# Performance work log

Hardware: AMD Instinct MI355X
Metric: run time of the kernel (lower is better)

The kernel has to match this reference:

```python
"""Bidirectional hybrid encoder trunk: DEPTH post-norm (DeepNorm) layers.

Each layer:
  z = x @ w_in  (single combined input projection, columns partitioned into
      [attention q | k | v | RG-LRU input | RG-LRU gelu gate | merge gate attn | merge gate rnn])
  branch A: banded-block sliding-window GQA (|i-j| <= 128) with partial rotary
            (first quarter of head dims, theta 5e5) and a learned per-head sink logit
  branch B: bidirectional RG-LRU (Griffin recurrent block): per-direction short
            width-4 depthwise conv (causal forward / anti-causal backward) and
            per-direction RG-LRU, directions summed, times gelu gate branch
  merge   : m = sigmoid(g_a) * (A @ w_proj_attn) + sigmoid(g_r) * (B @ w_proj_rnn)
  x <- LN(alpha * x + m @ w_out)
  channel mixer: GeGLU MLP with centred width-3 depthwise conv on the gate branch
  per-layer embedding: sigmoid(x @ w_ple_gate) * (p[i] @ w_ple)
  x <- LN(alpha * x + ffn(x) + ple)

Inputs: x (BATCH, SEQ, D_MODEL), p (DEPTH, BATCH, SEQ, 256), weights stacked over DEPTH.
Output: (BATCH, SEQ, D_MODEL).
"""
import jax, jax.numpy as jnp
from jax import lax
import numpy as np

D_MODEL = 1024
BATCH = 8
SEQ = 2048
DEPTH = 4

N_HEADS = 8
N_KV_HEADS = 2
HEAD_DIM = 128
Q_GROUP = N_HEADS // N_KV_HEADS
WINDOW = 128
BLOCK = 128
ROPE_THETA = 500000.0
ROPE_DIM = HEAD_DIM // 4
D_RNN = D_MODEL
N_RNN_BLOCKS = 4
RNN_BLOCK_W = D_RNN // N_RNN_BLOCKS
RNN_CONV_W = 4
RG_C = 8.0
D_FF = 3 * D_MODEL
FFN_CONV_W = 3
D_PLE = 256
LN_EPS = 1e-5
DN_ALPHA = (2 * DEPTH) ** 0.25
DN_BETA = (8 * DEPTH) ** -0.25

Q_WIDTH = N_HEADS * HEAD_DIM
KV_WIDTH = N_KV_HEADS * HEAD_DIM
IN_SIZES = (Q_WIDTH, KV_WIDTH, KV_WIDTH, D_RNN, D_RNN, D_MODEL, D_MODEL)
D_IN = sum(IN_SIZES)


def layer_norm(x, g, b):
    xf = x.astype(jnp.float32)
    mu = jnp.mean(xf, axis=-1, keepdims=True)
    var = jnp.mean(jnp.square(xf - mu), axis=-1, keepdims=True)
    y = (xf - mu) * lax.rsqrt(var + LN_EPS) * g.astype(jnp.float32) + b.astype(jnp.float32)
    return y.astype(x.dtype)


def rope_tables(seq_len, dtype):
    pos = jnp.arange(seq_len, dtype=jnp.float32)
    inv = ROPE_THETA ** (-jnp.arange(0, ROPE_DIM, 2, dtype=jnp.float32) / ROPE_DIM)
    ang = pos[:, None] * inv[None, :]
    return jnp.cos(ang).astype(dtype), jnp.sin(ang).astype(dtype)


def partial_rope(x, cos, sin):
    half = ROPE_DIM // 2
    x1, x2, rest = x[..., :half], x[..., half:ROPE_DIM], x[..., ROPE_DIM:]
    c = cos[None, :, None, :]
    s = sin[None, :, None, :]
    return jnp.concatenate([x1 * c - x2 * s, x2 * c + x1 * s, rest], axis=-1)


def band_blocks(t):
    bsz, s = t.shape[:2]
    nb = s // BLOCK
    tp = jnp.pad(t, ((0, 0), (BLOCK, BLOCK), (0, 0), (0, 0)))
    tb = tp.reshape(bsz, nb + 2, BLOCK, *t.shape[2:])
    return jnp.concatenate([tb[:, :-2], tb[:, 1:-1], tb[:, 2:]], axis=2)


def local_attention(q, k, v, sink):
    bsz, s = q.shape[:2]
    nb = s // BLOCK
    qb = q.reshape(bsz, nb, BLOCK, N_KV_HEADS, Q_GROUP, HEAD_DIM)
    kb = band_blocks(k)
    vb = band_blocks(v)
    logits = jnp.einsum('bnqhgd,bnkhd->bnhgqk', qb, kb,
                        preferred_element_type=jnp.float32) * (HEAD_DIM ** -0.5)
    qi = jnp.arange(BLOCK)[:, None]
    kj = jnp.arange(3 * BLOCK)[None, :]
    band = jnp.abs(kj - BLOCK - qi) <= WINDOW
    kpos = jnp.arange(nb)[:, None] * BLOCK - BLOCK + jnp.arange(3 * BLOCK)[None, :]
    in_range = (kpos >= 0) & (kpos < s)
    valid = band[None] & in_range[:, None, :]
    logits = jnp.where(valid[None, :, None, None], logits, -1e30)
    sink_col = jnp.broadcast_to(
        sink.astype(jnp.float32).reshape(1, 1, N_KV_HEADS, Q_GROUP, 1, 1),
        logits.shape[:-1] + (1,))
    probs = jax.nn.softmax(jnp.concatenate([logits, sink_col], axis=-1), axis=-1)[..., :-1]
    out = jnp.einsum('bnhgqk,bnkhd->bnqhgd', probs.astype(v.dtype), vb)
    return out.reshape(bsz, s, Q_WIDTH)


def directional_conv(x, w, b, reverse):
    kw = w.shape[0]
    s = x.shape[1]
    if reverse:
        xp = jnp.pad(x, ((0, 0), (0, kw - 1), (0, 0)))
        y = sum(w[k] * xp[:, k:k + s] for k in range(kw))
    else:
        xp = jnp.pad(x, ((0, 0), (kw - 1, 0), (0, 0)))
        y = sum(w[k] * xp[:, kw - 1 - k:kw - 1 - k + s] for k in range(kw))
    return y + b


def centred_conv(x, w, b):
    kw = w.shape[0]
    s = x.shape[1]
    pad = (kw - 1) // 2
    xp = jnp.pad(x, ((0, 0), (pad, pad), (0, 0)))
    return sum(w[k] * xp[:, k:k + s] for k in range(kw)) + b


def rg_lru(x, w_a, b_a, w_x, b_x, lam, reverse):
    bsz, s, c = x.shape
    xb = x.reshape(bsz, s, N_RNN_BLOCKS, RNN_BLOCK_W)
    gate_a = jax.nn.sigmoid(jnp.einsum('bsnc,ncd->bsnd', xb, w_a).reshape(bsz, s, c) + b_a)
    gate_x = jax.nn.sigmoid(jnp.einsum('bsnc,ncd->bsnd', xb, w_x).reshape(bsz, s, c) + b_x)
    log_a = -RG_C * gate_a.astype(jnp.float32) * jax.nn.softplus(-lam.astype(jnp.float32))
    a = jnp.exp(log_a)
    mult = jnp.sqrt(-jnp.expm1(2.0 * log_a))
    start = jnp.arange(s) == (s - 1 if reverse else 0)
    mult = jnp.where(start[None, :, None], 1.0, mult)
    u = x.astype(jnp.float32) * gate_x.astype(jnp.float32) * mult

    def combine(left, right):
        a_l, b_l = left
        a_r, b_r = right
        return a_l * a_r, a_r * b_l + b_r

    _, h = lax.associative_scan(combine, (a, u), reverse=reverse, axis=1)
    return h.astype(x.dtype)


def setup_inputs(seed: int = 0) -> dict:
    key = jax.random.key(seed)
    ks = jax.random.split(key, 32)
    f32 = jnp.float32
    L = DEPTH

    def nrm(k, shape, scale):
        return jax.random.normal(k, shape, f32) * scale

    rad = jax.random.uniform(ks[10], (L, 2, D_RNN), f32, 0.9, 0.999)
    return {
        "x": jax.random.normal(ks[0], (BATCH, SEQ, D_MODEL), f32),
        "p": jax.random.normal(ks[1], (DEPTH, BATCH, SEQ, D_PLE), f32),
        "ln_in_g": 1.0 + nrm(ks[2], (D_MODEL,), 0.02),
        "ln_in_b": nrm(ks[3], (D_MODEL,), 0.02),
        "w_in": nrm(ks[4], (L, D_MODEL, D_IN), D_MODEL ** -0.5),
        "attn_sink": nrm(ks[5], (L, N_HEADS), 0.5),
        "rnn_conv_w": nrm(ks[6], (L, 2, RNN_CONV_W, D_RNN), RNN_CONV_W ** -0.5),
        "rnn_conv_b": nrm(ks[7], (L, 2, D_RNN), 0.02),
        "rg_w_a": nrm(ks[8], (L, 2, N_RNN_BLOCKS, RNN_BLOCK_W, RNN_BLOCK_W), RNN_BLOCK_W ** -0.5),
        "rg_b_a": nrm(ks[9], (L, 2, D_RNN), 0.02),
        "rg_w_x": nrm(ks[11], (L, 2, N_RNN_BLOCKS, RNN_BLOCK_W, RNN_BLOCK_W), RNN_BLOCK_W ** -0.5),
        "rg_b_x": nrm(ks[12], (L, 2, D_RNN), 0.02),
        "rg_lambda": jnp.log(rad) - jnp.log1p(-rad),
        "w_proj_attn": nrm(ks[13], (L, Q_WIDTH, D_MODEL), Q_WIDTH ** -0.5),
        "w_proj_rnn": nrm(ks[14], (L, D_RNN, D_MODEL), D_RNN ** -0.5),
        "w_out": nrm(ks[15], (L, D_MODEL, D_MODEL), DN_BETA * D_MODEL ** -0.5),
        "ln1_g": 1.0 + nrm(ks[16], (L, D_MODEL), 0.02),
        "ln1_b": nrm(ks[17], (L, D_MODEL), 0.02),
        "w_up": nrm(ks[18], (L, D_MODEL, 2 * D_FF), D_MODEL ** -0.5),
        "ffn_conv_w": nrm(ks[19], (L, FFN_CONV_W, D_FF), FFN_CONV_W ** -0.5),
        "ffn_conv_b": nrm(ks[20], (L, D_FF), 0.02),
        "w_down": nrm(ks[21], (L, D_FF, D_MODEL), DN_BETA * D_FF ** -0.5),
        "w_ple": nrm(ks[22], (L, D_PLE, D_MODEL), DN_BETA * D_PLE ** -0.5),
        "w_ple_gate": nrm(ks[23], (L, D_MODEL, D_MODEL), D_MODEL ** -0.5),
        "ln2_g": 1.0 + nrm(ks[24], (L, D_MODEL), 0.02),
        "ln2_b": nrm(ks[25], (L, D_MODEL), 0.02),
    }


def reference(x, p, ln_in_g, ln_in_b, w_in, attn_sink, rnn_conv_w, rnn_conv_b,
              rg_w_a, rg_b_a, rg_w_x, rg_b_x, rg_lambda, w_proj_attn, w_proj_rnn,
              w_out, ln1_g, ln1_b, w_up, ffn_conv_w, ffn_conv_b, w_down,
              w_ple, w_ple_gate, ln2_g, ln2_b):
    bsz, s, _ = x.shape
    cos, sin = rope_tables(s, x.dtype)
    split_points = np.cumsum(IN_SIZES)[:-1].tolist()
    h = layer_norm(x, ln_in_g, ln_in_b)
    for i in range(DEPTH):
        z = h @ w_in[i]
        q, k, v, xr, yr, ga, gr = jnp.split(z, split_points, axis=-1)
        q = partial_rope(q.reshape(bsz, s, N_HEADS, HEAD_DIM), cos, sin)
        k = partial_rope(k.reshape(bsz, s, N_KV_HEADS, HEAD_DIM), cos, sin)
        v = v.reshape(bsz, s, N_KV_HEADS, HEAD_DIM)
        attn = local_attention(q, k, v, attn_sink[i])

        xf = directional_conv(xr, rnn_conv_w[i, 0], rnn_conv_b[i, 0], False)
        xb = directional_conv(xr, rnn_conv_w[i, 1], rnn_conv_b[i, 1], True)
        hr = (rg_lru(xf, rg_w_a[i, 0], rg_b_a[i, 0], rg_w_x[i, 0], rg_b_x[i, 0], rg_lambda[i, 0], False)
              + rg_lru(xb, rg_w_a[i, 1], rg_b_a[i, 1], rg_w_x[i, 1], rg_b_x[i, 1], rg_lambda[i, 1], True))
        rnn = hr * jax.nn.gelu(yr)

        merged = (jax.nn.sigmoid(ga) * (attn @ w_proj_attn[i])
                  + jax.nn.sigmoid(gr) * (rnn @ w_proj_rnn[i]))
        h = layer_norm(DN_ALPHA * h + merged @ w_out[i], ln1_g[i], ln1_b[i])

        gate, val = jnp.split(h @ w_up[i], 2, axis=-1)
        gate = centred_conv(gate, ffn_conv_w[i], ffn_conv_b[i])
        ffn = (jax.nn.gelu(gate) * val) @ w_down[i]
        ple = jax.nn.sigmoid(h @ w_ple_gate[i]) * (p[i] @ w_ple[i])
        h = layer_norm(DN_ALPHA * h + ffn + ple, ln2_g[i], ln2_b[i])
    return h
```

## Files before the change

kernel.hip:

```cpp
#include <hip/hip_runtime.h>
#include <hip/hip_cooperative_groups.h>
#include <cstdio>
#include <cstdint>
namespace cg = cooperative_groups;

#define LAS __attribute__((address_space(3)))
#define DI __device__ __forceinline__
typedef unsigned short bf16;
typedef short bf16x8 __attribute__((ext_vector_type(8)));
typedef float f32x4 __attribute__((ext_vector_type(4)));
typedef float f32x16 __attribute__((ext_vector_type(16)));
typedef unsigned u32x4 __attribute__((ext_vector_type(4)));
typedef unsigned u32x2 __attribute__((ext_vector_type(2)));
typedef __bf16 bf16x2_t __attribute__((ext_vector_type(2)));
typedef float f32x2_t __attribute__((ext_vector_type(2)));

constexpr int BATCH = 8, SEQ = 2048, D = 1024, DEPTH = 4, M = BATCH * SEQ;
constexpr int NH = 8, NKV = 2, HD = 128, DIN = 5632, DFF = 3072, DPLE = 256;
constexpr float LN_EPS = 1e-5f;
constexpr float DN_ALPHA = 1.6817928305074290f;
constexpr float LOG2E = 1.4426950408889634f;
constexpr float QSCALE = 0.08838834764831845f * LOG2E;

constexpr size_t MiB = 1u << 20;
// ... 29 lines not shown
#pragma unroll
    for (int o = 1; o < 64; o <<= 1) v += shx(v, o, lane);
    return v;
}
DI int get_tid(int wid_s) { int l; asm volatile("v_mbcnt_lo_u32_b32 %0, -1, 0\n\tv_mbcnt_hi_u32_b32 %0, -1, %0" : "=v"(l)); return wid_s * 64 + l; }
#define LDS_WAIT() asm volatile("s_waitcnt lgkmcnt(0)" ::: "memory")

namespace pg8 {
constexpr int BM = 256, BK = 64, HALF = 128, HTB = HALF * BK * 2, NXCD = 8, WGM = 8;
DI int lds_byte(int r, int c) { const int st = (r >> 4) * 2 + (c >> 5), rr = r & 15, cc = c & 31, ob = rr * 64 + cc * 2; return st * 1024 + (ob ^ (((ob >> 9) & 1) << 5)); }
DI void stage_rc(int b, int& R, int& C) { const int st = b / 1024, sb = b % 1024, swz = sb ^ (((sb >> 9) & 1) << 5); R = (st >> 1) * 16 + swz / 64; C = (st & 1) * 32 + (swz % 64) / 2; }
DI int perm32(int rho) { const int n = rho >> 4, i = rho & 15; return 8 * (i >> 2) + 4 * n + (i & 3); }
struct Unit { int pm, pn, g; };

struct TileOrder {
    int nM, nN, nwg, G, c; const char* Ab; const char* Bb; size_t atile, btile;
    DI void init(int Mr, int N, int G_, int c_, const void* A, int lda, const void* Bt, int K) { nM = Mr / BM; nN = N / BM; nwg = nM * nN; G = G_; c = c_; Ab = (const char*)A; Bb = (const char*)Bt; atile = (size_t)BM * lda * 2; btile = (size_t)BM * K * 2; }
    DI bool next(int i, Unit& u) const {
        const int L = i * G + c; if (L >= nwg) return false;
        int wgid = L; { const int q = nwg / NXCD, r = nwg % NXCD, xcd = wgid % NXCD, off = wgid / NXCD; wgid = (xcd < r ? xcd * (q + 1) : r * (q + 1) + (xcd - r) * q) + off; }
        const int nig = WGM * nN, gid = wgid / nig, fm = gid * WGM, gsz = (nM - fm) < WGM ? (nM - fm) : WGM;
        u.pm = fm + ((wgid % nig) % gsz); u.pn = (wgid % nig) / gsz; u.g = 0; return true;
    }
    DI const char* A(const Unit& u) const { return Ab + (size_t)u.pm * atile; }
    DI const char* B(const Unit& u) const { return Bb + (size_t)u.pn * btile; }
};
struct GateOrder {
    int G, c; const char* Ab; const char* Bb;
    DI bool next(int i, Unit& u) const {
        const int L = i * G + c; if (L >= 1024) return false;
        const int id = (L & 7) * 128 + (L >> 3); u.g = id >> 7; u.pm = (id & 127) >> 1; u.pn = id & 1; return true;
    }
    DI const char* A(const Unit& u) const { const int dir = u.g >> 2, blk = u.g & 3; return Ab + (((size_t)dir * M + (size_t)u.pm * 256) * 1024 + blk * 256) * 2; }
    DI const char* B(const Unit& u) const { return Bb + ((size_t)u.g * 512 + u.pn * 256) * 256 * 2; }
};

template <class Epi, class Sched>
DI void gemm_phase(LAS unsigned char* lds, const int wid_s, const int K, const int lda, const Sched& S, const Epi& E) {
    int tid_ = get_tid(wid_s);
    const int tid = tid_, wid = __builtin_amdgcn_readfirstlane(tid >> 6), lane = tid & 63, wr = wid >> 2, wc = wid & 3, fr = lane & 15, fq = lane >> 4;
    const int nt = K / BK;
    unsigned voffA[2], voffB[2];
#pragma unroll
    for (int i = 0; i < 2; ++i) { int R, C; stage_rc(tid * 16 + i * 8192, R, C); const int Rb = (R & ~31) + perm32(R & 31);
        voffA[i] = (unsigned)(R * lda + C) * 2u; voffB[i] = (unsigned)(Rb * K + C) * 2u; }
    const size_t kstep = (size_t)(BK * 2);
    const size_t hstepA = (size_t)HALF * lda * 2, hstepB = (size_t)HALF * K * 2;
    const unsigned ldsw = (unsigned)wid * 1024u;
    const int aoff = lds_byte(wr * 64 + fr, fq * 8), boff = lds_byte(wc * 32 + fr, fq * 8);
#define PG8_SA(b, h) (((b) * 2 + (h)) * HTB)
#define PG8_SB(b, h) ((4 + (b) * 2 + (h)) * HTB)
#define PG8_STAGE(bufoff, gbase, voff) do { _Pragma("unroll") for (int _i = 0; _i < 2; ++_i) \
        __builtin_amdgcn_global_load_lds((const unsigned*)((const char*)(gbase) + (voff)[_i]), (LAS unsigned*)(lds + (bufoff) + ldsw + _i * 8192), 16, 0, 0); } while (0)
#define PG8_LDA(dst, b, h) do { _Pragma("unroll") for (int m = 0; m < 4; ++m) _Pragma("unroll") for (int k = 0; k < 2; ++k) dst[m][k] = *(const LAS bf16x8*)(lds + PG8_SA(b, h) + aoff + m * 2048 + k * 1024); } while (0)
#define PG8_LDB(dst, b, h) do { _Pragma("unroll") for (int n = 0; n < 2; ++n) _Pragma("unroll") for (int k = 0; k < 2; ++k) dst[n][k] = *(const LAS bf16x8*)(lds + PG8_SB(b, h) + boff + n * 2048 + k * 1024); } while (0)
#define PG8_MMA(ai, bj, At, Bt) do { __builtin_amdgcn_s_setprio(1); _Pragma("unroll") for (int m = 0; m < 4; ++m) _Pragma("unroll") for (int n = 0; n < 2; ++n) _Pragma("unroll") for (int k = 0; k < 2; ++k) \
        acc[ai][bj][m][n] = __builtin_amdgcn_mfma_f32_16x16x32_bf16(Bt[n][k], At[m][k], acc[ai][bj][m][n], 0, 0, 0); __builtin_amdgcn_s_setprio(0); } while (0)
#define PG8_WAIT_V(n) asm volatile("s_waitcnt vmcnt(" #n ")" ::: "memory")
#define PG8_WAIT_L(n) asm volatile("s_waitcnt lgkmcnt(" #n ")" ::: "memory")
#define PG8_BAR __builtin_amdgcn_s_barrier()
#define PG8_SCHED __builtin_amdgcn_sched_barrier(0)
    PG8_SCHED;
    Unit cur, nxt; int ui = 0;
    if (!S.next(0, cur)) return;
    f32x4 acc[2][2][4][2];
#pragma unroll
    for (int a = 0; a < 2; ++a)
#pragma unroll
        for (int b = 0; b < 2; ++b)
#pragma unroll
            for (int m = 0; m < 4; ++m)
#pragma unroll
                for (int n = 0; n < 2; ++n) acc[a][b][m][n] = (f32x4){0.f, 0.f, 0.f, 0.f};
    bf16x8 At[4][2], B0[2][2], B1[2][2];
    const char* cA = S.A(cur); const char* cB = S.B(cur);
    PG8_STAGE(PG8_SB(0, 0), cB, voffB); PG8_STAGE(PG8_SB(0, 1), cB + hstepB, voffB); PG8_STAGE(PG8_SA(0, 0), cA, voffA); PG8_STAGE(PG8_SA(0, 1), cA + hstepA, voffA);
    if (wr == 1) PG8_BAR;
    PG8_WAIT_V(2); PG8_BAR;
    PG8_STAGE(PG8_SB(1, 0), cB + kstep, voffB); PG8_STAGE(PG8_SA(1, 0), cA + kstep, voffA); PG8_STAGE(PG8_SB(1, 1), cB + hstepB + kstep, voffB);
    PG8_WAIT_V(6); PG8_BAR;
    for (;;) {
        const bool has_next = S.next(ui + 1, nxt);
        const char* nA = has_next ? S.A(nxt) : cA; const char* nB = has_next ? S.B(nxt) : cB;
        for (int t = 0; t < nt; t += 2) {
            const bool last = (t == nt - 2);
            const char* a1 = cA + (size_t)(t + 1) * kstep;
            const char* a2 = last ? nA : cA + (size_t)(t + 2) * kstep; const char* b2 = last ? nB : cB + (size_t)(t + 2) * kstep;
            const char* a3 = a2 + kstep; const char* b3 = b2 + kstep;
            PG8_LDB(B0, 0, 0); PG8_LDB(B1, 0, 1); PG8_SCHED; PG8_LDA(At, 0, 0); PG8_STAGE(PG8_SA(1, 1), a1 + hstepA, voffA);
            PG8_WAIT_V(8); PG8_WAIT_L(0); PG8_BAR; PG8_MMA(0, 0, At, B0); PG8_MMA(0, 1, At, B1); PG8_BAR; PG8_SCHED;
            PG8_LDA(At, 0, 1); PG8_STAGE(PG8_SB(0, 0), b2, voffB); PG8_STAGE(PG8_SB(0, 1), b2 + hstepB, voffB); PG8_STAGE(PG8_SA(0, 0), a2, voffA);
            PG8_WAIT_V(8); PG8_WAIT_L(0); PG8_BAR; PG8_MMA(1, 0, At, B0); PG8_MMA(1, 1, At, B1); PG8_BAR; PG8_SCHED;
            PG8_LDB(B0, 1, 0); PG8_LDB(B1, 1, 1); PG8_SCHED; PG8_LDA(At, 1, 0); PG8_STAGE(PG8_SA(0, 1), a2 + hstepA, voffA);
            PG8_WAIT_V(8); PG8_WAIT_L(0); PG8_BAR; PG8_MMA(0, 0, At, B0); PG8_MMA(0, 1, At, B1); PG8_BAR; PG8_SCHED;
            PG8_LDA(At, 1, 1); PG8_STAGE(PG8_SB(1, 0), b3, voffB); PG8_STAGE(PG8_SB(1, 1), b3 + hstepB, voffB); PG8_STAGE(PG8_SA(1, 0), a3, voffA);
            PG8_WAIT_V(8); PG8_WAIT_L(0); PG8_BAR; PG8_MMA(1, 0, At, B0); PG8_MMA(1, 1, At, B1); PG8_BAR; PG8_SCHED;
        }
        if (wr == 0) PG8_BAR;
        if constexpr (!Epi::AFTER_DRAIN) E(acc, cur, wr, wc, fr, fq);
        if (!has_next) break;
#pragma unroll
        for (int a = 0; a < 2; ++a)
#pragma unroll
            for (int b = 0; b < 2; ++b)
#pragma unroll
                for (int m = 0; m < 4; ++m)
#pragma unroll
                    for (int n = 0; n < 2; ++n) acc[a][b][m][n] = (f32x4){0.f, 0.f, 0.f, 0.f};
        cur = nxt; cA = nA; cB = nB; ++ui;
        if (wr == 1) PG8_BAR;
    }
    PG8_WAIT_V(0);
    PG8_BAR;
    PG8_SCHED;
    if constexpr (Epi::AFTER_DRAIN) E.fused(acc, cur, wr, wc, fr, fq, lds, tid);
#undef PG8_SA
#undef PG8_SB
#undef PG8_STAGE
#undef PG8_LDA
#undef PG8_LDB
#undef PG8_MMA
#undef PG8_WAIT_V
#undef PG8_WAIT_L
#undef PG8_BAR
#undef PG8_SCHED
}
}
using pg8::Unit;
typedef f32x4 AccT[2][2][4][2];
#define EPI_ARGS const f32x4 (&acc)[2][2][4][2], const Unit& u, int wr, int wc, int fr, int fq
#define EPI_FOR_ROWS _Pragma("unroll") for (int ai = 0; ai < 2; ++ai) _Pragma("unroll") for (int m = 0; m < 4; ++m)
#define EPI_ROW (u.pm * 256 + ai * 128 + wr * 64 + m * 16 + fr)
#define EPI_V8(bj) { acc[ai][bj][m][0][0], acc[ai][bj][m][0][1], acc[ai][bj][m][0][2], acc[ai][bj][m][0][3], acc[ai][bj][m][1][0], acc[ai][bj][m][1][1], acc[ai][bj][m][1][2], acc[ai][bj][m][1][3] }

struct EpiIn {
    static constexpr bool AFTER_DRAIN = false;
    bf16* Z; const float* rope;
    DI void operator()(EPI_ARGS) const {
        const int pn = u.pn; size_t base; int ldc, colt, mode;
        if (pn < 4) { base = Z_Q; ldc = 1024; colt = pn * 256; mode = 0; }
        else if (pn == 4) { base = Z_K; ldc = 256; colt = 0; mode = 0; }
        else if (pn == 5) { base = Z_V; ldc = 256; colt = 0; mode = 1; }
        else { const int arr = (pn - 6) >> 2; base = (size_t)M * (1536 + 1024 * arr); ldc = 1024; colt = ((pn - 6) & 3) * 256; mode = arr <= 1 ? 1 : 3; }
        const float qs = pn < 4 ? QSCALE : 1.f;
        const bool rope_w = (mode == 0) && (wc == 0);
        EPI_FOR_ROWS {
            const int row = EPI_ROW;
            bf16* rowp = Z + base + (size_t)row * ldc + colt + wc * 32 + 8 * fq;
            f32x4 cs[4];
            if (rope_w) { const f32x4* rp = (const f32x4*)(rope + ((row & (SEQ - 1)) * 16 + 8 * (fq & 1)) * 2);
#pragma unroll
                for (int i = 0; i < 4; ++i) cs[i] = rp[i]; }
#pragma unroll
            for (int bj = 0; bj < 2; ++bj) {
                float v[8] = EPI_V8(bj);
                if (mode == 0) {
                    if (rope_w) {
#pragma unroll
                        for (int e = 0; e < 8; ++e) { const float pr = shx(v[e], 32, fq * 16 + fr); const float cc = cs[e >> 1][(e & 1) * 2], ss = cs[e >> 1][(e & 1) * 2 + 1];
                            v[e] = v[e] * cc + (fq < 2 ? -pr * ss : pr * ss); }
                    }
#pragma unroll
                    for (int e = 0; e < 8; ++e) v[e] *= qs;
                } else if (mode == 2) {
#pragma unroll
                    for (int e = 0; e < 8; ++e) v[e] = gelu_t(v[e]);
                } else if (mode == 3) {
#pragma unroll
                    for (int e = 0; e < 8; ++e) v[e] = sigm(v[e]);
                }
                *(u32x4*)(rowp + bj * 128) = pack8(v);
            }
        }
    }
};
struct EpiGate {
    static constexpr bool AFTER_DRAIN = false;
    const bf16* XFB; bf16* LA; bf16* U; const float* b_a; const float* b_x; const float* lam;
    DI void operator()(EPI_ARGS) const {
        const int dir = u.g >> 2, blk = u.g & 3;
        const int ch0 = blk * 256 + u.pn * 128 + wc * 32 + 8 * fq;
        float ba[8], bx[8], cl[8];
#pragma unroll
        for (int e = 0; e < 8; ++e) { ba[e] = -LOG2E * b_a[dir * 1024 + ch0 + e]; bx[e] = -LOG2E * b_x[dir * 1024 + ch0 + e];
            const float l = lam[dir * 1024 + ch0 + e]; cl[e] = -8.f * __builtin_amdgcn_logf(1.f + __builtin_amdgcn_exp2f(-LOG2E * l)); }
        u32x4 xw[2][4];
        EPI_FOR_ROWS xw[ai][m] = *(const u32x4*)(XFB + ((size_t)dir * M + EPI_ROW) * 1024 + ch0);
        EPI_FOR_ROWS {
            const int row = EPI_ROW;
            const size_t off = ((size_t)dir * M + row) * 1024 + ch0;
            float x[8]; unpack8(xw[ai][m], x);
            const float va[8] = EPI_V8(0); const float vx[8] = EPI_V8(1);
            float la[8], uu[8];
#pragma unroll
            for (int e = 0; e < 8; ++e) {
                const float ea = 1.f + __builtin_amdgcn_exp2f(fminf(-LOG2E * va[e] + ba[e], 60.f)), ex = 1.f + __builtin_amdgcn_exp2f(fminf(-LOG2E * vx[e] + bx[e], 60.f));
                const float r = __builtin_amdgcn_rcpf(ea * ex);
                la[e] = (r * ex) * cl[e]; uu[e] = x[e] * (r * ea); }
            *(u32x4*)(LA + off) = pack8(la); *(u32x4*)(U + off) = pack8(uu);
            __builtin_amdgcn_sched_barrier(0);
        }
    }
};
enum { EP_PA = 0, EP_PR, EP_PLE1, EP_PLE2 };
template <int MODE> struct EpiX {
    static constexpr bool AFTER_DRAIN = false;
    float* F;
    float* TR;
    const bf16* S;
    bf16* O;
    struct RowIn { f32x4 t[2][2]; f32x4 r[2][2]; u32x4 s[2]; };
    DI void load(RowIn& in, size_t off0) const {
#pragma unroll
        for (int bj = 0; bj < 2; ++bj) { const size_t off = off0 + bj * 128;
            if constexpr (MODE == EP_PA || MODE == EP_PR) in.s[bj] = *(const u32x4*)(S + off);
            if constexpr (MODE == EP_PR || MODE == EP_PLE2) { in.t[bj][0] = *(const f32x4*)(F + off); in.t[bj][1] = *(const f32x4*)(F + off + 4); }
            if constexpr (MODE == EP_PLE2) { in.r[bj][0] = *(const f32x4*)(TR + off); in.r[bj][1] = *(const f32x4*)(TR + off + 4); } }
    }
    DI void operator()(EPI_ARGS) const {
        const size_t base = (size_t)(u.pm * 256 + wr * 64 + fr) * 1024 + u.pn * 256 + wc * 32 + 8 * fq;
        RowIn buf[2];
        if constexpr (MODE != EP_PLE1) load(buf[0], base);
#pragma unroll
        for (int it = 0; it < 8; ++it) {
            const int ai = it >> 2, m = it & 3;
            const size_t off0 = base + (size_t)(ai * 128 + m * 16) * 1024;
            if constexpr (MODE != EP_PLE1) { if (it + 1 < 8) load(buf[(it + 1) & 1], base + (size_t)(((it + 1) >> 2) * 128 + ((it + 1) & 3) * 16) * 1024); }
            const RowIn& in = buf[it & 1];
#pragma unroll
            for (int bj = 0; bj < 2; ++bj) {
                const size_t off = off0 + bj * 128;
                float v[8] = EPI_V8(bj);
                if constexpr (MODE == EP_PA) { float sg[8]; unpack8(in.s[bj], sg);
                    *(f32x4*)(F + off) = (f32x4){v[0] * sg[0], v[1] * sg[1], v[2] * sg[2], v[3] * sg[3]}; *(f32x4*)(F + off + 4) = (f32x4){v[4] * sg[4], v[5] * sg[5], v[6] * sg[6], v[7] * sg[7]}; }
                if constexpr (MODE == EP_PR) { float sg[8]; unpack8(in.s[bj], sg); const f32x4 t0 = in.t[bj][0], t1 = in.t[bj][1];
                    float r[8] = {t0[0] + v[0] * sg[0], t0[1] + v[1] * sg[1], t0[2] + v[2] * sg[2], t0[3] + v[3] * sg[3], t1[0] + v[4] * sg[4], t1[1] + v[5] * sg[5], t1[2] + v[6] * sg[6], t1[3] + v[7] * sg[7]};
                    *(u32x4*)(O + off) = pack8(r); }
                if constexpr (MODE == EP_PLE1) { *(f32x4*)(F + off) = (f32x4){v[0], v[1], v[2], v[3]}; *(f32x4*)(F + off + 4) = (f32x4){v[4], v[5], v[6], v[7]}; }
                if constexpr (MODE == EP_PLE2) { const f32x4 p0 = in.t[bj][0], p1 = in.t[bj][1], t0 = in.r[bj][0], t1 = in.r[bj][1];
                    *(f32x4*)(TR + off) = (f32x4){DN_ALPHA * t0[0] + sigm(v[0]) * p0[0], DN_ALPHA * t0[1] + sigm(v[1]) * p0[1], DN_ALPHA * t0[2] + sigm(v[2]) * p0[2], DN_ALPHA * t0[3] + sigm(v[3]) * p0[3]};
                    *(f32x4*)(TR + off + 4) = (f32x4){DN_ALPHA * t1[0] + sigm(v[4]) * p1[0], DN_ALPHA * t1[1] + sigm(v[5]) * p1[1], DN_ALPHA * t1[2] + sigm(v[6]) * p1[2], DN_ALPHA * t1[3] + sigm(v[7]) * p1[3]}; }
            }
            if constexpr (MODE != EP_PLE1) __builtin_amdgcn_sched_barrier(0);
        }
    }
};
struct EpiLn {
    static constexpr bool AFTER_DRAIN = true;
    float* trunk; bf16* HB; const float* g; const float* bt; unsigned long long* X; unsigned* cnt; float scale;
    DI void operator()(EPI_ARGS) const {}
    DI void fused(f32x4 (&acc)[2][2][4][2], const Unit& u, int wr, int wc, int fr, int fq, LAS unsigned char* lds, int tid) const {
        LAS f32x2_t* P = (LAS f32x2_t*)lds;
        LAS f32x2_t* Sst = (LAS f32x2_t*)(lds + 8192);
        const int lane = fq * 16 + fr;
        const int col0 = u.pn * 256 + wc * 32 + 8 * fq;
        const float* tbase = trunk + (size_t)(u.pm * 256 + wr * 64 + fr) * 1024 + col0;
        f32x4 tb[2][2][2];
#pragma unroll
        for (int bj = 0; bj < 2; ++bj)
#pragma unroll
            for (int n = 0; n < 2; ++n) tb[0][bj][n] = *(const f32x4*)(tbase + bj * 128 + 4 * n);
#pragma unroll
        for (int it = 0; it < 8; ++it) {
            const int ai = it >> 2, m = it & 3; float s1 = 0.f, s2 = 0.f;
            if (it + 1 < 8) { const float* tp = tbase + (size_t)(((it + 1) >> 2) * 128 + ((it + 1) & 3) * 16) * 1024;
#pragma unroll
                for (int bj = 0; bj < 2; ++bj)
#pragma unroll
                    for (int n = 0; n < 2; ++n) tb[(it + 1) & 1][bj][n] = *(const f32x4*)(tp + bj * 128 + 4 * n); }
#pragma unroll
            for (int bj = 0; bj < 2; ++bj)
#pragma unroll
                for (int n = 0; n < 2; ++n) { const f32x4 y = acc[ai][bj][m][n] + scale * tb[it & 1][bj][n]; acc[ai][bj][m][n] = y;
                    s1 += (y[0] + y[1]) + (y[2] + y[3]); s2 += (y[0] * y[0] + y[1] * y[1]) + (y[2] * y[2] + y[3] * y[3]); }
            s1 += shx(s1, 16, lane); s2 += shx(s2, 16, lane); s1 += shx(s1, 32, lane); s2 += shx(s2, 32, lane);
            if (fq == 0) P[(ai * 128 + wr * 64 + m * 16 + fr) * 4 + wc] = (f32x2_t){s1, s2};
            __builtin_amdgcn_sched_barrier(0);
        }
        LDS_WAIT(); __builtin_amdgcn_s_barrier(); asm volatile("" ::: "memory");
        unsigned long long* slot = X + ((size_t)u.pm * 256 + (tid & 255)) * 4;
        if (tid < 256) { const f32x2_t a = P[tid * 4 + 0], b = P[tid * 4 + 1], c2 = P[tid * 4 + 2], d = P[tid * 4 + 3];
            const float t1 = (a.x + b.x) + (c2.x + d.x), t2 = (a.y + b.y) + (c2.y + d.y);
            __hip_atomic_store(slot + u.pn, ((unsigned long long)__float_as_uint(t2) << 32) | __float_as_uint(t1), __ATOMIC_RELAXED, __HIP_MEMORY_SCOPE_AGENT); }
        asm volatile("s_waitcnt vmcnt(0)" ::: "memory"); __builtin_amdgcn_s_barrier(); asm volatile("" ::: "memory");
        if (tid == 0) {
            __hip_atomic_fetch_add(cnt + u.pm * 16, 1u, __ATOMIC_RELAXED, __HIP_MEMORY_SCOPE_AGENT);
            unsigned sp = 0; while (__hip_atomic_load(cnt + u.pm * 16, __ATOMIC_RELAXED, __HIP_MEMORY_SCOPE_AGENT) < 4u) { __builtin_amdgcn_s_sleep(1); if (++sp > (1u << 22)) break; }
            __builtin_amdgcn_fence(__ATOMIC_ACQUIRE, "agent"); asm volatile("s_waitcnt vmcnt(0)" ::: "memory");
        }
        __builtin_amdgcn_s_barrier(); asm volatile("" ::: "memory");
        if (tid < 256) { float t1 = 0.f, t2 = 0.f;
#pragma unroll
            for (int j = 0; j < 4; ++j) { const unsigned long long v = __hip_atomic_load(slot + j, __ATOMIC_RELAXED, __HIP_MEMORY_SCOPE_AGENT); t1 += __uint_as_float((unsigned)v); t2 += __uint_as_float((unsigned)(v >> 32)); }
            const float mean = t1 * (1.f / D), var = fmaxf(t2 * (1.f / D) - mean * mean, 0.f);
            Sst[tid] = (f32x2_t){mean, __builtin_amdgcn_rsqf(var + LN_EPS)}; }
        LDS_WAIT(); __builtin_amdgcn_s_barrier(); asm volatile("" ::: "memory");
        f32x4 gg[2][2], bb[2][2];
#pragma unroll
        for (int bj = 0; bj < 2; ++bj)
#pragma unroll
            for (int n = 0; n < 2; ++n) { gg[bj][n] = *(const f32x4*)(g + col0 + bj * 128 + 4 * n); bb[bj][n] = *(const f32x4*)(bt + col0 + bj * 128 + 4 * n); }
        EPI_FOR_ROWS {
            const int row = EPI_ROW; const f32x2_t st = Sst[ai * 128 + wr * 64 + m * 16 + fr];
#pragma unroll
            for (int bj = 0; bj < 2; ++bj) { const size_t off = (size_t)row * 1024 + col0 + bj * 128;
                const f32x4 o0 = (acc[ai][bj][m][0] - st.x) * st.y * gg[bj][0] + bb[bj][0], o1 = (acc[ai][bj][m][1] - st.x) * st.y * gg[bj][1] + bb[bj][1];
                *(f32x4*)(trunk + off) = o0; *(f32x4*)(trunk + off + 4) = o1;
                *(u32x4*)(HB + off) = (u32x4){pk2(o0[0], o0[1]), pk2(o0[2], o0[3]), pk2(o1[0], o1[1]), pk2(o1[2], o1[3])}; }
            if (m & 1) __builtin_amdgcn_sched_barrier(0);
        }
    }
};
DI float dpp_ror1(float v) { return __int_as_float(__builtin_amdgcn_update_dpp(0, __float_as_int(v), 0x121, 0xf, 0xf, false)); }
DI float dpp_ror15(float v) { return __int_as_float(__builtin_amdgcn_update_dpp(0, __float_as_int(v), 0x12F, 0xf, 0xf, false)); }
constexpr size_t SIDE_STRIDE = 3 * DFF;
struct EpiUpG {
    static constexpr bool AFTER_DRAIN = false;
    bf16* ACT; float* SIDE; const float* fw; const float* fb; LAS float* xch;
    DI void operator()(EPI_ARGS) const {
        const int ch0 = u.pn * 128 + wc * 32 + 8 * fq;
        float w0[8], w1[8], w2[8], bb[8];
        { const f32x4 a0 = *(const f32x4*)(fw + ch0), a1 = *(const f32x4*)(fw + ch0 + 4), b0 = *(const f32x4*)(fw + DFF + ch0), b1 = *(const f32x4*)(fw + DFF + ch0 + 4),
                      c0 = *(const f32x4*)(fw + 2 * DFF + ch0), c1 = *(const f32x4*)(fw + 2 * DFF + ch0 + 4), d0 = *(const f32x4*)(fb + ch0), d1 = *(const f32x4*)(fb + ch0 + 4);
#pragma unroll
// ... 330 lines not shown
    XcdBarrier b; b.bar = bar; b.x = xb_xcc_id(); b.st = st;
    if (tid == 0) (void)xb_add(&bar[XB_XCNT(b.x)], 1u);
    return b;
}
__device__ __forceinline__ void xcd_barrier_complete(unsigned* bar, unsigned x, unsigned& nloc, unsigned& nx) {
    const unsigned G = gridDim.x * gridDim.y * gridDim.z;
    unsigned sum, cnt, mine, sp = 0u;
    for (;;) {
        sum = 0u; cnt = 0u; mine = 0u;
#pragma unroll
        for (unsigned j = 0; j < 16; ++j) { const unsigned c = xb_ld(&bar[XB_XCNT(j)]); sum += c; cnt += (c > 0u) ? 1u : 0u; mine = (j == x) ? c : mine; }
        if (sum == G) break;
        __builtin_amdgcn_s_sleep(1);
        if ((++sp & 255u) == 0u) { if (xb_ld(&bar[XB_TMO])) break; if (sp > XB_SPIN_CAP) { atomicAdd(&bar[XB_TMO], 1u); break; } }
    }
    nloc = mine > 0u ? mine : 1u; nx = cnt > 0u ? cnt : 1u;
}

__device__ __forceinline__ void xcd_barrier(const XcdBarrier& b, int tid) {
    asm volatile("s_waitcnt vmcnt(0)" ::: "memory");
    __syncthreads();
    if (tid == 0) {
        unsigned* bar = b.bar;
        __builtin_amdgcn_s_waitcnt(0);
        unsigned nloc = b.st[0], nx = b.st[1];
        if (nloc == 0u) { xcd_barrier_complete(bar, b.x, nloc, nx); b.st[0] = nloc; b.st[1] = nx; }
        const unsigned old = xb_add(&bar[XB_XSUB(b.x)], 1u);
        const unsigned gen = old / nloc;
        if (old + 1u == (gen + 1u) * nloc) {
            __builtin_amdgcn_fence(__ATOMIC_RELEASE, "agent");
            asm volatile("s_waitcnt vmcnt(0)" ::: "memory");
            const unsigned og = xb_add(&bar[XB_TOP], 1u);
            const unsigned tg = og / nx;
            if (og + 1u == (tg + 1u) * nx) xb_add(&bar[XB_TOPGEN], 1u);
            else XB_SPIN(xb_ld(&bar[XB_TOPGEN]) == tg, bar);
            __builtin_amdgcn_fence(__ATOMIC_ACQUIRE, "agent");
            xb_add(&bar[XB_XGEN(b.x)], 1u);
            asm volatile("s_waitcnt vmcnt(0)" ::: "memory");
        } else {
            XB_SPIN(xb_ld(&bar[XB_XGEN(b.x)]) == gen, bar);
            __builtin_amdgcn_fence(__ATOMIC_ACQUIRE, "agent");
            asm volatile("s_waitcnt vmcnt(0)" ::: "memory");
        }
    }
    __syncthreads();
}

struct Args { InPtrs I; float* out; unsigned char* ws; int ph_lo, ph_hi; };
#ifndef ONLY
#define ONLY -1
#endif
#define CASE_ON(n) if constexpr (ONLY < 0 || ONLY == (n))
#ifndef PROBE_K
#define PROBE_K -1
#endif
constexpr int PH_PER_LAYER = 9 + (PROBE_K >= 0 ? 1 : 0), N_PHASES = 1 + DEPTH * PH_PER_LAYER;

__global__ void __launch_bounds__(512, 2) fwd_kernel(Args args) {
    extern __shared__ __attribute__((aligned(16))) unsigned char lds_raw[];
    LAS unsigned char* lds = (LAS unsigned char*)lds_raw;
    cg::grid_group grid = cg::this_grid();
    const int wid_s = __builtin_amdgcn_readfirstlane((int)threadIdx.x >> 6);
    XcdBarrier bar;
    {
        const int tid0 = get_tid(wid_s);
        unsigned* barw = (unsigned*)(args.ws + WS_BAR);
        volatile LAS unsigned* st = (volatile LAS unsigned*)(lds + 131072 + 64);
        if (blockIdx.x == 0) { for (int i = tid0; i < XCD_BAR_WORDS; i += 512) __hip_atomic_store(barw + i, 0u, __ATOMIC_RELAXED, __HIP_MEMORY_SCOPE_AGENT);
            unsigned* cw = (unsigned*)(args.ws + WS_CNT); for (int i = tid0; i < CNT_WORDS; i += 512) __hip_atomic_store(cw + i, 0u, __ATOMIC_RELAXED, __HIP_MEMORY_SCOPE_AGENT); }
        if (tid0 < 2) st[tid0] = 0u;
        __syncthreads();
        grid.sync();
        bar = xcd_barrier_post(barw, st, tid0);
    }
    for (int ph = args.ph_lo; ph < args.ph_hi; ++ph) {
        kptr_t kp = (kptr_t)__builtin_amdgcn_kernarg_segment_ptr(); asm volatile("" : "+s"(kp));
        float* trunk = *(float* const __attribute__((address_space(4)))*)(kp + 208);
        unsigned char* ws = *(unsigned char* const __attribute__((address_space(4)))*)(kp + 216);
        const int wave = wid_s;
        int G = gridDim.x, c = blockIdx.x; asm volatile("" : "+s"(G), "+s"(c));
        const int gw = c * 8 + wave, NGW = G * 8;
        float* rope = (float*)(ws + WS_ROPE);
        bf16* Wb = (bf16*)(ws + WS_W); bf16* PB = (bf16*)(ws + WS_PB); bf16* HB = (bf16*)(ws + WS_HB); bf16* Z = (bf16*)(ws + WS_Z);
        bf16* ATT = (bf16*)(ws + WS_ATT); bf16* XFB = (bf16*)(ws + WS_XFB); bf16* UB = (bf16*)(ws + WS_EXTRA); float* T = (float*)(ws + WS_EXTRA);
        bf16* LAb = Z; bf16* HG = XFB; bf16* ACT = Z; float* SIDE = (float*)(ws + WS_ATT);
        if (ph > args.ph_lo) { xcd_barrier(bar, get_tid(wid_s));
#ifdef PROBE_SYNC2
            xcd_barrier(bar, get_tid(wid_s));
#endif
        }
        if (ph == 0) { CASE_ON(100) {
            const int tid = get_tid(wid_s), lane = tid & 63;
            convert_layer(kp, ws, 0, CJ_ALL, lds, gw, NGW, wave, lane);
            ln_rows(INP(0), trunk, HB, INP(2), INP(3), gw, NGW, lane);
            rope_table(rope, c * 512 + tid, G * 512); }
            continue;
        }
        const int l = (ph - 1) / PH_PER_LAYER; int k = (ph - 1) % PH_PER_LAYER; if (PROBE_K >= 0 && k == 9) k = PROBE_K;
        switch (k) {
        case 0: CASE_ON(0) {
            pg8::TileOrder S; S.init(M, DIN, G, c, HB, D, Wb + W_IN, D);
            EpiIn E{Z, rope};
            pg8::gemm_phase(lds, wid_s, D, D, S, E);
        } break;
        case 1: CASE_ON(1) {
            attn_phase(wid_s, lds, Z + Z_Q, Z + Z_K, Z + Z_V, ATT, INP(5) + l * NH, c, G);
            conv_phase(wid_s, Z + Z_XR, XFB, INP(6) + (size_t)l * 2 * 4 * D, INP(7) + (size_t)l * 2 * D, c, G);
            __syncthreads();
            const int lane = get_tid(wid_s) & 63;
            if (l > 0) convert_layer(kp, ws, l, CJ_DN, lds, gw, NGW, wave, lane);
            if (l + 1 < DEPTH) convert_layer(kp, ws, l + 1, CJ_IN, lds, gw, NGW, wave, lane);
        } break;
        case 2: CASE_ON(2) {
            pg8::GateOrder S{G, c, (const char*)XFB, (const char*)(Wb + W_G)};
            EpiGate E{XFB, LAb, UB, INP(9) + (size_t)l * 2 * D, INP(11) + (size_t)l * 2 * D, INP(12) + (size_t)l * 2 * D};
            pg8::gemm_phase(lds, wid_s, 256, 1024, S, E);
        } break;
        case 3: CASE_ON(3) {
            scan_phase(wid_s, lds, LAb, UB, Z + Z_GY, HG, c, G);
            __syncthreads();
            if (l + 1 < DEPTH) convert_layer(kp, ws, l + 1, CJ_G, lds, gw, NGW, wave, get_tid(wid_s) & 63);
        } break;
        case 4: CASE_ON(4) {
            { pg8::TileOrder S; S.init(M, D, G, c, ATT, D, Wb + W_PA, D); EpiX<EP_PA> E{T, nullptr, Z + Z_SA, nullptr}; pg8::gemm_phase(lds, wid_s, D, D, S, E); }
            { pg8::TileOrder S; S.init(M, D, G, c, HG, D, Wb + W_PR, D); EpiX<EP_PR> E{T, nullptr, Z + Z_SR, HB}; pg8::gemm_phase(lds, wid_s, D, D, S, E); }
        } break;
        case 5: CASE_ON(5) {
            pg8::TileOrder S; S.init(M, D, G, c, HB, D, Wb + W_O, D);
            EpiLn E{trunk, HB, INP(16) + (size_t)l * D, INP(17) + (size_t)l * D, (unsigned long long*)(ws + WS_ATT + 16 * MiB), (unsigned*)(ws + WS_CNT) + (2 * l) * 1024, DN_ALPHA};
            pg8::gemm_phase(lds, wid_s, D, D, S, E);
        } break;
        case 6: CASE_ON(6) {
            pg8::TileOrder S; S.init(M, 2 * DFF, G, c, HB, D, Wb + W_UP, D);
            EpiUpG E{ACT, SIDE, INP(19) + (size_t)l * 3 * DFF, INP(20) + (size_t)l * DFF, (LAS float*)(lds + 131072 + 1024)};
            pg8::gemm_phase(lds, wid_s, D, D, S, E);
        } break;
        case 7: CASE_ON(7) {
            geglu_fix(wid_s, ACT, SIDE, INP(19) + (size_t)l * 3 * DFF, INP(20) + (size_t)l * DFF, c, G);
            { pg8::TileOrder S; S.init(M, D, G, c, PB, DPLE, Wb + W_PLE, DPLE); EpiX<EP_PLE1> E{T, nullptr, nullptr, nullptr}; pg8::gemm_phase(lds, wid_s, DPLE, DPLE, S, E); }
            { pg8::TileOrder S; S.init(M, D, G, c, HB, D, Wb + W_PG, D); EpiX<EP_PLE2> E{T, trunk, nullptr, nullptr}; pg8::gemm_phase(lds, wid_s, D, D, S, E); }
            if (l + 1 < DEPTH) convert_layer(kp, ws, l + 1, CJ_PA | CJ_PR | CJ_O, lds, gw, NGW, wave, get_tid(wid_s) & 63);
        } break;
        case 8: CASE_ON(8) {
            pg8::TileOrder S; S.init(M, D, G, c, ACT, DFF, Wb + W_DN, DFF);
            EpiLn E{trunk, HB, INP(24) + (size_t)l * D, INP(25) + (size_t)l * D, (unsigned long long*)(ws + WS_ATT + 16 * MiB), (unsigned*)(ws + WS_CNT) + (2 * l + 1) * 1024, 1.f};
            pg8::gemm_phase(lds, wid_s, DFF, DFF, S, E);
            __syncthreads();
            if (l + 1 < DEPTH) convert_layer(kp, ws, l + 1, CJ_UP | CJ_PLE | CJ_PG | CJ_P, lds, gw, NGW, wave, get_tid(wid_s) & 63);
        } break;
        }
    }
}

extern "C" void kernel_launch(void* const* d_in, const int* in_sizes, int n_in, void* d_out, int out_size, void* d_ws, size_t ws_size, hipStream_t stream) {
    static int grid = 0;
    if (grid == 0) {
        if (n_in != 26 || out_size != M * D || ws_size < WS_END) { fprintf(stderr, "kernel_launch: unexpected sizes n_in %d out %d ws %zu\n", n_in, out_size, ws_size); grid = -1; return; }
        int dev = 0, cus = 0, per_cu = 0;
        hipGetDevice(&dev); hipDeviceGetAttribute(&cus, hipDeviceAttributeMultiprocessorCount, dev);
        if (hipFuncSetAttribute((const void*)fwd_kernel, hipFuncAttributeMaxDynamicSharedMemorySize, LDS_BYTES) != hipSuccess) { fprintf(stderr, "kernel_launch: hipFuncSetAttribute failed\n"); grid = -1; return; }
        hipOccupancyMaxActiveBlocksPerMultiprocessor(&per_cu, (const void*)fwd_kernel, 512, LDS_BYTES);
        (void)hipGetLastError();
        if (per_cu < 1) per_cu = 1;
        grid = cus * 1;
        if (grid > 256) grid = 256;
        if (grid != 256) { fprintf(stderr, "kernel_launch: needs a 256-CU device (one 256x256 unit per workgroup in the fused-LayerNorm phases)\n"); grid = -1; return; }
        fprintf(stderr, "kernel_launch: cus %d per_cu %d grid %d ws %zu\n", cus, per_cu, grid, ws_size);
    }
    if (grid < 0) return;
    Args a{};
    for (int i = 0; i < 26; ++i) a.I.in[i] = (const float*)d_in[i];
    a.out = (float*)d_out; a.ws = (unsigned char*)d_ws; a.ph_lo = 0; a.ph_hi = N_PHASES;
    void* kargs[] = {&a};
    hipError_t e = hipLaunchCooperativeKernel((const void*)fwd_kernel, dim3(grid), dim3(512), kargs, LDS_BYTES, stream);
    if (e != hipSuccess) fprintf(stderr, "kernel_launch: cooperative launch failed: %s\n", hipGetErrorString(e));
}
```

Baseline: 4.294 ms.

## Store merge temporaries in bf16, regroup weight conversion, add probe lite mode

The fp32 temporary used by the attention-projection and PLE epilogues now lives in bf16, which halves its write and read traffic at some cost in precision. Per-layer weight conversion moves out of the scan, PLE and down-projection phases into the input-projection phase. There the upper half of the workgroups convert all of a layer's non-input weights right after the GEMM, so the conversion is meant to overlap with input-projection imbalance. The change also adds unroll 1 on the GEMM k-loop and a PROBE_LITE switch that thins the input-projection epilogue on a probe rerun.

```diff
diff --git a/kernel.hip b/kernel.hip
--- a/kernel.hip
+++ b/kernel.hip
@@ -135,6 +135,7 @@
     for (;;) {
         const bool has_next = S.next(ui + 1, nxt);
         const char* nA = has_next ? S.A(nxt) : cA; const char* nB = has_next ? S.B(nxt) : cB;
+#pragma unroll 1
         for (int t = 0; t < nt; t += 2) {
             const bool last = (t == nt - 2);
             const char* a1 = cA + (size_t)(t + 1) * kstep;
@@ -188,13 +189,15 @@
 
 struct EpiIn {
     static constexpr bool AFTER_DRAIN = false;
-    bf16* Z; const float* rope;
+    bf16* Z; const float* rope; int lite;
     DI void operator()(EPI_ARGS) const {
+        if (lite == 2) return;
         const int pn = u.pn; size_t base; int ldc, colt, mode;
         if (pn < 4) { base = Z_Q; ldc = 1024; colt = pn * 256; mode = 0; }
         else if (pn == 4) { base = Z_K; ldc = 256; colt = 0; mode = 0; }
         else if (pn == 5) { base = Z_V; ldc = 256; colt = 0; mode = 1; }
         else { const int arr = (pn - 6) >> 2; base = (size_t)M * (1536 + 1024 * arr); ldc = 1024; colt = ((pn - 6) & 3) * 256; mode = arr <= 1 ? 1 : 3; }
+        if (lite == 1) mode = 1;
         const float qs = pn < 4 ? QSCALE : 1.f;
         const bool rope_w = (mode == 0) && (wc == 0);
         EPI_FOR_ROWS {
@@ -258,22 +261,22 @@
 enum { EP_PA = 0, EP_PR, EP_PLE1, EP_PLE2 };
 template <int MODE> struct EpiX {
     static constexpr bool AFTER_DRAIN = false;
-    float* F;
+    bf16* Tb;
     float* TR;
     const bf16* S;
     bf16* O;
-    struct RowIn { f32x4 t[2][2]; f32x4 r[2][2]; u32x4 s[2]; };
+    struct RowIn { u32x4 t[2]; f32x4 r[2][2]; u32x4 s[2]; };
     DI void load(RowIn& in, size_t off0) const {
 #pragma unroll
         for (int bj = 0; bj < 2; ++bj) { const size_t off = off0 + bj * 128;
             if constexpr (MODE == EP_PA || MODE == EP_PR) in.s[bj] = *(const u32x4*)(S + off);
-            if constexpr (MODE == EP_PR || MODE == EP_PLE2) { in.t[bj][0] = *(const f32x4*)(F + off); in.t[bj][1] = *(const f32x4*)(F + off + 4); }
+            if constexpr (MODE == EP_PR || MODE == EP_PLE2) in.t[bj] = *(const u32x4*)(Tb + off);
             if constexpr (MODE == EP_PLE2) { in.r[bj][0] = *(const f32x4*)(TR + off); in.r[bj][1] = *(const f32x4*)(TR + off + 4); } }
     }
     DI void operator()(EPI_ARGS) const {
         const size_t base = (size_t)(u.pm * 256 + wr * 64 + fr) * 1024 + u.pn * 256 + wc * 32 + 8 * fq;
         RowIn buf[2];
-        if constexpr (MODE != EP_PLE1) load(buf[0], base);
+        if constexpr (MODE == EP_PR || MODE == EP_PLE2 || MODE == EP_PA) load(buf[0], base);
 #pragma unroll
         for (int it = 0; it < 8; ++it) {
             const int ai = it >> 2, m = it & 3;
@@ -285,14 +288,17 @@
                 const size_t off = off0 + bj * 128;
                 float v[8] = EPI_V8(bj);
                 if constexpr (MODE == EP_PA) { float sg[8]; unpack8(in.s[bj], sg);
-                    *(f32x4*)(F + off) = (f32x4){v[0] * sg[0], v[1] * sg[1], v[2] * sg[2], v[3] * sg[3]}; *(f32x4*)(F + off + 4) = (f32x4){v[4] * sg[4], v[5] * sg[5], v[6] * sg[6], v[7] * sg[7]}; }
-                if constexpr (MODE == EP_PR) { float sg[8]; unpack8(in.s[bj], sg); const f32x4 t0 = in.t[bj][0], t1 = in.t[bj][1];
-                    float r[8] = {t0[0] + v[0] * sg[0], t0[1] + v[1] * sg[1], t0[2] + v[2] * sg[2], t0[3] + v[3] * sg[3], t1[0] + v[4] * sg[4], t1[1] + v[5] * sg[5], t1[2] + v[6] * sg[6], t1[3] + v[7] * sg[7]};
-                    *(u32x4*)(O + off) = pack8(r); }
-                if constexpr (MODE == EP_PLE1) { *(f32x4*)(F + off) = (f32x4){v[0], v[1], v[2], v[3]}; *(f32x4*)(F + off + 4) = (f32x4){v[4], v[5], v[6], v[7]}; }
-                if constexpr (MODE == EP_PLE2) { const f32x4 p0 = in.t[bj][0], p1 = in.t[bj][1], t0 = in.r[bj][0], t1 = in.r[bj][1];
-                    *(f32x4*)(TR + off) = (f32x4){DN_ALPHA * t0[0] + sigm(v[0]) * p0[0], DN_ALPHA * t0[1] + sigm(v[1]) * p0[1], DN_ALPHA * t0[2] + sigm(v[2]) * p0[2], DN_ALPHA * t0[3] + sigm(v[3]) * p0[3]};
-                    *(f32x4*)(TR + off + 4) = (f32x4){DN_ALPHA * t1[0] + sigm(v[4]) * p1[0], DN_ALPHA * t1[1] + sigm(v[5]) * p1[1], DN_ALPHA * t1[2] + sigm(v[6]) * p1[2], DN_ALPHA * t1[3] + sigm(v[7]) * p1[3]}; }
+#pragma unroll
+                    for (int e = 0; e < 8; ++e) v[e] *= sg[e];
+                    *(u32x4*)(Tb + off) = pack8(v); }
+                if constexpr (MODE == EP_PR) { float sg[8], t[8]; unpack8(in.s[bj], sg); unpack8(in.t[bj], t);
+#pragma unroll
+                    for (int e = 0; e < 8; ++e) v[e] = t[e] + v[e] * sg[e];
+                    *(u32x4*)(O + off) = pack8(v); }
+                if constexpr (MODE == EP_PLE1) { *(u32x4*)(Tb + off) = pack8(v); }
+                if constexpr (MODE == EP_PLE2) { float p[8]; unpack8(in.t[bj], p); const f32x4 t0 = in.r[bj][0], t1 = in.r[bj][1];
+                    *(f32x4*)(TR + off) = (f32x4){DN_ALPHA * t0[0] + sigm(v[0]) * p[0], DN_ALPHA * t0[1] + sigm(v[1]) * p[1], DN_ALPHA * t0[2] + sigm(v[2]) * p[2], DN_ALPHA * t0[3] + sigm(v[3]) * p[3]};
+                    *(f32x4*)(TR + off + 4) = (f32x4){DN_ALPHA * t1[0] + sigm(v[4]) * p[4], DN_ALPHA * t1[1] + sigm(v[5]) * p[5], DN_ALPHA * t1[2] + sigm(v[6]) * p[6], DN_ALPHA * t1[3] + sigm(v[7]) * p[7]}; }
             }
             if constexpr (MODE != EP_PLE1) __builtin_amdgcn_sched_barrier(0);
         }
@@ -789,7 +795,7 @@
         const int gw = c * 8 + wave, NGW = G * 8;
         float* rope = (float*)(ws + WS_ROPE);
         bf16* Wb = (bf16*)(ws + WS_W); bf16* PB = (bf16*)(ws + WS_PB); bf16* HB = (bf16*)(ws + WS_HB); bf16* Z = (bf16*)(ws + WS_Z);
-        bf16* ATT = (bf16*)(ws + WS_ATT); bf16* XFB = (bf16*)(ws + WS_XFB); bf16* UB = (bf16*)(ws + WS_EXTRA); float* T = (float*)(ws + WS_EXTRA);
+        bf16* ATT = (bf16*)(ws + WS_ATT); bf16* XFB = (bf16*)(ws + WS_XFB); bf16* UB = (bf16*)(ws + WS_EXTRA); bf16* T = (bf16*)(ws + WS_EXTRA);
         bf16* LAb = Z; bf16* HG = XFB; bf16* ACT = Z; float* SIDE = (float*)(ws + WS_ATT);
         if (ph > args.ph_lo) { xcd_barrier(bar, get_tid(wid_s));
 #ifdef PROBE_SYNC2
@@ -806,17 +812,25 @@
         const int l = (ph - 1) / PH_PER_LAYER; int k = (ph - 1) % PH_PER_LAYER; if (PROBE_K >= 0 && k == 9) k = PROBE_K;
         switch (k) {
         case 0: CASE_ON(0) {
+#ifndef PROBE_LITE
+#define PROBE_LITE 0
+#endif
+            const bool rerun = (ph - 1) % PH_PER_LAYER == 9;
             pg8::TileOrder S; S.init(M, DIN, G, c, HB, D, Wb + W_IN, D);
-            EpiIn E{Z, rope};
+            EpiIn E{Z, rope, rerun ? PROBE_LITE : 0};
             pg8::gemm_phase(lds, wid_s, D, D, S, E);
+            {
+                kptr_t kp2 = (kptr_t)__builtin_amdgcn_kernarg_segment_ptr(); int c2 = blockIdx.x, ph2 = ph; asm volatile("" : "+s"(kp2), "+s"(c2), "+s"(ph2));
+                const int l2 = (ph2 - 1) / PH_PER_LAYER, k2 = (ph2 - 1) % PH_PER_LAYER;
+                unsigned char* ws2 = *(unsigned char* const __attribute__((address_space(4)))*)(kp2 + 216);
+                if (l2 > 0 && c2 >= 128 && k2 == 0) { kptr_t kp = kp2; convert_layer(kp, ws2, l2, CJ_ALL & ~CJ_IN, lds, (c2 - 128) * 8 + wid_s, 128 * 8, wid_s, get_tid(wid_s) & 63); }
+            }
         } break;
         case 1: CASE_ON(1) {
             attn_phase(wid_s, lds, Z + Z_Q, Z + Z_K, Z + Z_V, ATT, INP(5) + l * NH, c, G);
             conv_phase(wid_s, Z + Z_XR, XFB, INP(6) + (size_t)l * 2 * 4 * D, INP(7) + (size_t)l * 2 * D, c, G);
             __syncthreads();
-            const int lane = get_tid(wid_s) & 63;
-            if (l > 0) convert_layer(kp, ws, l, CJ_DN, lds, gw, NGW, wave, lane);
-            if (l + 1 < DEPTH) convert_layer(kp, ws, l + 1, CJ_IN, lds, gw, NGW, wave, lane);
+            if (l + 1 < DEPTH) convert_layer(kp, ws, l + 1, CJ_IN, lds, gw, NGW, wave, get_tid(wid_s) & 63);
         } break;
         case 2: CASE_ON(2) {
             pg8::GateOrder S{G, c, (const char*)XFB, (const char*)(Wb + W_G)};
@@ -825,8 +839,6 @@
         } break;
         case 3: CASE_ON(3) {
             scan_phase(wid_s, lds, LAb, UB, Z + Z_GY, HG, c, G);
-            __syncthreads();
-            if (l + 1 < DEPTH) convert_layer(kp, ws, l + 1, CJ_G, lds, gw, NGW, wave, get_tid(wid_s) & 63);
         } break;
         case 4: CASE_ON(4) {
             { pg8::TileOrder S; S.init(M, D, G, c, ATT, D, Wb + W_PA, D); EpiX<EP_PA> E{T, nullptr, Z + Z_SA, nullptr}; pg8::gemm_phase(lds, wid_s, D, D, S, E); }
@@ -846,14 +858,11 @@
             geglu_fix(wid_s, ACT, SIDE, INP(19) + (size_t)l * 3 * DFF, INP(20) + (size_t)l * DFF, c, G);
             { pg8::TileOrder S; S.init(M, D, G, c, PB, DPLE, Wb + W_PLE, DPLE); EpiX<EP_PLE1> E{T, nullptr, nullptr, nullptr}; pg8::gemm_phase(lds, wid_s, DPLE, DPLE, S, E); }
             { pg8::TileOrder S; S.init(M, D, G, c, HB, D, Wb + W_PG, D); EpiX<EP_PLE2> E{T, trunk, nullptr, nullptr}; pg8::gemm_phase(lds, wid_s, D, D, S, E); }
-            if (l + 1 < DEPTH) convert_layer(kp, ws, l + 1, CJ_PA | CJ_PR | CJ_O, lds, gw, NGW, wave, get_tid(wid_s) & 63);
         } break;
         case 8: CASE_ON(8) {
             pg8::TileOrder S; S.init(M, D, G, c, ACT, DFF, Wb + W_DN, DFF);
             EpiLn E{trunk, HB, INP(24) + (size_t)l * D, INP(25) + (size_t)l * D, (unsigned long long*)(ws + WS_ATT + 16 * MiB), (unsigned*)(ws + WS_CNT) + (2 * l + 1) * 1024, 1.f};
             pg8::gemm_phase(lds, wid_s, DFF, DFF, S, E);
-            __syncthreads();
-            if (l + 1 < DEPTH) convert_layer(kp, ws, l + 1, CJ_UP | CJ_PLE | CJ_PG | CJ_P, lds, gw, NGW, wave, get_tid(wid_s) & 63);
         } break;
         }
     }
```

Result: faster. 4.210 ms (-2.0%).
